# Kernel optimization log

Measured on AMD Instinct MI355X. Metric: run time of the kernel, lower is better.

Reference implementation:

```python
import math
import jax, jax.numpy as jnp
from jax import lax
import numpy as np

D_MODEL = 1024
BATCH = 8
SEQ = 2048
DEPTH = 2

D_FF = 2816
HALF_STEP = 0.5
N_MOD = 9
EPS = 1e-6

SB_HEADS = 4
SB_DIM = 64
SB_BLOCK = 128
SB_W = SB_HEADS * SB_DIM

GDN_HEADS = 4
GDN_DK = 128
GDN_DV = 128
GDN_CONV = 4
GDN_CHUNK = 64
GDN_WK = GDN_HEADS * GDN_DK
GDN_WV = GDN_HEADS * GDN_DV

HG_HEADS = 4
HG_DK = 64
HG_DV = 64
HG_CHUNK = 64
HG_WK = HG_HEADS * HG_DK
HG_WV = HG_HEADS * HG_DV

D_MIX = SB_W + GDN_WV + HG_WV
IN_SIZES = (SB_W, SB_W, SB_W, GDN_WK, GDN_WK, GDN_WV, GDN_WV, GDN_HEADS, GDN_HEADS,
            HG_WK, HG_WK, HG_WV, HG_WV)
D_IN = sum(IN_SIZES)
SPLITS = tuple(int(s) for s in np.cumsum(IN_SIZES)[:-1])


def _rms_norm(x, gain):
    x32 = x.astype(jnp.float32)
    y = x32 * lax.rsqrt(jnp.mean(x32 * x32, axis=-1, keepdims=True) + EPS)
    return (y * gain.astype(jnp.float32)).astype(x.dtype)


def _l2_normalize(x):
    x32 = x.astype(jnp.float32)
    return x32 * lax.rsqrt(jnp.sum(x32 * x32, axis=-1, keepdims=True) + EPS)


def _modulate(h, shift, scale):
    return h * (1.0 + scale[:, None, :]) + shift[:, None, :]


def _swiglu(h, w_in, w_out):
    gate, up = jnp.split(h @ w_in, 2, axis=-1)
    return (jax.nn.silu(gate) * up) @ w_out


def _causal_depthwise_conv(x, w):
    return lax.conv_general_dilated(
        x, w[:, None, :].astype(x.dtype), window_strides=(1,),
        padding=((GDN_CONV - 1, 0),), dimension_numbers=('NWC', 'WIO', 'NWC'),
        feature_group_count=x.shape[-1])


def _to_chunks(x, chunk):
    b, t, h = x.shape[:3]
    x = x.reshape((b, t // chunk, chunk, h) + x.shape[3:])
    x = jnp.moveaxis(x, 3, 2)
    return jnp.moveaxis(x, 1, 0)


def _from_chunks(o):
    n, b, h, c, e = o.shape
    return o.transpose(1, 0, 3, 2, 4).reshape(b, n * c, h, e)


def _stick_breaking_attention(q, k, v):
    seq, d = q.shape[1], q.shape[3]
    q = q.transpose(0, 2, 1, 3).astype(jnp.float32)
    k = k.transpose(0, 2, 1, 3).astype(jnp.float32)
    v = v.transpose(0, 2, 1, 3).astype(jnp.float32)
    scale = d ** -0.5
    outs = []
    for blk in range(seq // SB_BLOCK):
        start = blk * SB_BLOCK
        end = start + SB_BLOCK
        qb = q[:, :, start:end]
        kb = k[:, :, :end]
        vb = v[:, :, :end]
        z = jnp.einsum('bhtd,bhsd->bhts', qb, kb) * scale
        t_idx = start + jnp.arange(SB_BLOCK)[:, None]
        s_idx = jnp.arange(end)[None, :]
        causal = s_idx < t_idx
        log_keep = jnp.where(causal, -jax.nn.softplus(z), 0.0)
        between = lax.cumsum(log_keep, axis=3, reverse=True) - log_keep
        log_w = jnp.where(causal, jax.nn.log_sigmoid(z) + between, -jnp.inf)
        outs.append(jnp.einsum('bhts,bhsd->bhtd', jnp.exp(log_w), vb))
    o = jnp.concatenate(outs, axis=2)
    return o.transpose(0, 2, 1, 3)


def _gated_delta_rule(q, k, v, log_a, beta):
    c = GDN_CHUNK
    dk, dv = q.shape[-1], v.shape[-1]
    q, k, v = (_to_chunks(t, c) for t in (q, k, v))
    log_a = _to_chunks(log_a, c)
    beta = _to_chunks(beta, c)
    g = jnp.cumsum(log_a, axis=-1)
    incl = jnp.tril(jnp.ones((c, c), dtype=bool))
    strict = jnp.tril(jnp.ones((c, c), dtype=bool), k=-1)
    decay = jnp.exp(jnp.where(incl, g[..., :, None] - g[..., None, :], -jnp.inf))
    k_beta = k * beta[..., None]
    a_kk = jnp.where(strict, jnp.einsum('nbhcd,nbhsd->nbhcs', k_beta, k) * decay, 0.0)
    eye = jnp.eye(c, dtype=jnp.float32)
    rhs = jnp.concatenate([v * beta[..., None], k_beta * jnp.exp(g)[..., None]], axis=-1)
    sol = lax.linalg.triangular_solve(eye + a_kk, rhs, left_side=True, lower=True,
                                      unit_diagonal=True)
    u, w = sol[..., :dv], sol[..., dv:]
    a_qk = jnp.einsum('nbhcd,nbhsd->nbhcs', q, k) * decay
    q_dec = q * jnp.exp(g)[..., None]
    k_dec = k * jnp.exp(g[..., -1:] - g)[..., None]
    chunk_decay = jnp.exp(g[..., -1])

    def step(state, xs):
        u_c, w_c, a_c, qd_c, kd_c, cd_c = xs
        v_new = u_c - jnp.einsum('bhcd,bhde->bhce', w_c, state)
        o = jnp.einsum('bhcd,bhde->bhce', qd_c, state) + jnp.einsum('bhcs,bhse->bhce', a_c, v_new)
        state = state * cd_c[..., None, None] + jnp.einsum('bhcd,bhce->bhde', kd_c, v_new)
        return state, o

    state0 = jnp.zeros(q.shape[1:3] + (dk, dv), jnp.float32)
    _, o = lax.scan(step, state0, (u, w, a_qk, q_dec, k_dec, chunk_decay))
    return _from_chunks(o)


def _hgrn2_recurrence(q, k, v, log_f):
    c = HG_CHUNK
    dk, dv = q.shape[-1], v.shape[-1]
    q, k, v, log_f = (_to_chunks(t, c) for t in (q, k, v, log_f))
    b = jnp.cumsum(log_f, axis=-2)
    incl = jnp.tril(jnp.ones((c, c), dtype=bool))[:, :, None]

    def step(state, xs):
        q_c, k_c, v_c, b_c = xs
        pair = jnp.exp(jnp.where(incl, b_c[..., :, None, :] - b_c[..., None, :, :], -jnp.inf))
        attn = jnp.einsum('bhtd,bhtsd,bhsd->bhts', q_c, pair, k_c)
        b_last = b_c[..., -1:, :]
        o = (jnp.einsum('bhtd,bhde->bhte', q_c * jnp.exp(b_c), state)
             + jnp.einsum('bhts,bhse->bhte', attn, v_c))
        state = (jnp.exp(b_last[..., 0, :])[..., None] * state
                 + jnp.einsum('bhsd,bhse->bhde', k_c * jnp.exp(b_last - b_c), v_c))
        return state, o

    state0 = jnp.zeros(q.shape[1:3] + (dk, dv), jnp.float32)
    _, o = lax.scan(step, state0, (q, k, v, b))
    return _from_chunks(o)


def _hybrid_mixer(h, w_in, conv_w, A_log, dt_bias, sb_gain, gdn_gain, hg_gain, lower_bound, w_out):
    bsz, seq, _ = h.shape
    f32 = jnp.float32
    proj = h @ w_in
    (sb_q, sb_k, sb_v, gd_q, gd_k, gd_v, gd_z, gd_b, gd_a,
     hg_q, hg_f, hg_i, hg_g) = jnp.split(proj, SPLITS, axis=-1)

    def heads(t, n):
        return t.reshape(bsz, seq, n, -1)

    o_sb = _stick_breaking_attention(heads(sb_q, SB_HEADS), heads(sb_k, SB_HEADS),
                                     heads(sb_v, SB_HEADS))
    o_sb = _rms_norm(o_sb, sb_gain).reshape(bsz, seq, SB_W)

    qkv = jax.nn.silu(_causal_depthwise_conv(jnp.concatenate([gd_q, gd_k, gd_v], axis=-1), conv_w))
    gq, gk, gv = jnp.split(qkv, [GDN_WK, 2 * GDN_WK], axis=-1)
    gq = _l2_normalize(heads(gq, GDN_HEADS)) * (GDN_DK ** -0.5)
    gk = _l2_normalize(heads(gk, GDN_HEADS))
    gv = heads(gv, GDN_HEADS).astype(f32)
    beta = jax.nn.sigmoid(gd_b.astype(f32))
    log_a = -jnp.exp(A_log.astype(f32)) * jax.nn.softplus(gd_a.astype(f32) + dt_bias.astype(f32))
    o_gd = _gated_delta_rule(gq, gk, gv, log_a, beta)
    o_gd = (_rms_norm(o_gd, gdn_gain) * jax.nn.silu(heads(gd_z, GDN_HEADS).astype(f32)))
    o_gd = o_gd.reshape(bsz, seq, GDN_WV)

    lb = lower_bound.astype(f32)
    f_pre = hg_f.astype(f32)
    log_f = jnp.logaddexp(jnp.log(lb), jnp.log1p(-lb) + jax.nn.log_sigmoid(f_pre))
    k_in = (1.0 - lb) * jax.nn.sigmoid(-f_pre)
    q_c = jax.nn.silu(hg_q.astype(f32))
    o_hg = _hgrn2_recurrence(heads(q_c, HG_HEADS), heads(k_in, HG_HEADS),
                             heads(hg_i.astype(f32), HG_HEADS), heads(log_f, HG_HEADS))
    o_hg = (_rms_norm(o_hg, hg_gain) * jax.nn.silu(heads(hg_g, HG_HEADS).astype(f32)))
    o_hg = o_hg.reshape(bsz, seq, HG_WV)

    o = jnp.concatenate([o_sb.astype(f32), o_gd, o_hg], axis=-1).astype(h.dtype)
    return o @ w_out


def setup_inputs(seed: int = 0) -> dict:
    key = jax.random.key(seed)
    ks = jax.random.split(key, 24)

    def nrm(k, shape, scale):
        return jax.random.normal(k, shape, jnp.float32) * scale

    def gain(k, shape):
        return 1.0 + nrm(k, shape, 0.02)

    dt = jnp.exp(jax.random.uniform(ks[10], (DEPTH, GDN_HEADS), jnp.float32,
                                    minval=math.log(1e-3), maxval=math.log(1e-1)))
    return {
        'x': nrm(ks[0], (BATCH, SEQ, D_MODEL), 1.0),
        'c': nrm(ks[1], (BATCH, D_MODEL), 1.0),
        'ffn1_norm': gain(ks[2], (DEPTH, D_MODEL)),
        'ffn1_w_in': nrm(ks[3], (DEPTH, D_MODEL, 2 * D_FF), D_MODEL ** -0.5),
        'ffn1_w_out': nrm(ks[4], (DEPTH, D_FF, D_MODEL), D_FF ** -0.5),
        'mix_norm': gain(ks[5], (DEPTH, D_MODEL)),
        'mix_w_in': nrm(ks[6], (DEPTH, D_MODEL, D_IN), D_MODEL ** -0.5),
        'gdn_conv_w': nrm(ks[7], (DEPTH, GDN_CONV, GDN_WK * 2 + GDN_WV), GDN_CONV ** -0.5),
        'gdn_A_log': jnp.log(jax.random.uniform(ks[8], (DEPTH, GDN_HEADS), jnp.float32,
                                                minval=1.0, maxval=16.0)),
        'gdn_dt_bias': dt + jnp.log(-jnp.expm1(-dt)),
        'sb_out_norm': gain(ks[11], (DEPTH, SB_DIM)),
        'gdn_out_norm': gain(ks[12], (DEPTH, GDN_DV)),
        'hg_out_norm': gain(ks[13], (DEPTH, HG_DV)),
        'hg_lb_logits': nrm(ks[14], (DEPTH, HG_WK), 0.1),
        'mix_w_out': nrm(ks[15], (DEPTH, D_MIX, D_MODEL), D_MIX ** -0.5),
        'ffn2_norm': gain(ks[16], (DEPTH, D_MODEL)),
        'ffn2_w_in': nrm(ks[17], (DEPTH, D_MODEL, 2 * D_FF), D_MODEL ** -0.5),
        'ffn2_w_out': nrm(ks[18], (DEPTH, D_FF, D_MODEL), D_FF ** -0.5),
        'ada_w': nrm(ks[19], (DEPTH, D_MODEL, N_MOD * D_MODEL), 0.5 * D_MODEL ** -0.5),
        'ada_b': nrm(ks[20], (DEPTH, N_MOD * D_MODEL), 0.01),
        'final_norm': gain(ks[21], (D_MODEL,)),
    }


def reference(x, c, ffn1_norm, ffn1_w_in, ffn1_w_out, mix_norm, mix_w_in, gdn_conv_w,
              gdn_A_log, gdn_dt_bias, sb_out_norm, gdn_out_norm, hg_out_norm, hg_lb_logits,
              mix_w_out, ffn2_norm, ffn2_w_in, ffn2_w_out, ada_w, ada_b, final_norm):
    lb_cum = jnp.cumsum(jax.nn.softmax(hg_lb_logits.astype(jnp.float32), axis=0), axis=0)
    lower_bounds = lb_cum - lb_cum[0:1]
    c_act = jax.nn.silu(c)
    bsz = x.shape[0]
    for layer in range(DEPTH):
        mod = (c_act @ ada_w[layer] + ada_b[layer]).reshape(bsz, N_MOD, D_MODEL)
        m = [mod[:, i] for i in range(N_MOD)]
        h = _modulate(_rms_norm(x, ffn1_norm[layer]), m[0], m[1])
        x = x + HALF_STEP * m[2][:, None, :] * _swiglu(h, ffn1_w_in[layer], ffn1_w_out[layer])
        h = _modulate(_rms_norm(x, mix_norm[layer]), m[3], m[4])
        y = _hybrid_mixer(h, mix_w_in[layer], gdn_conv_w[layer], gdn_A_log[layer],
                          gdn_dt_bias[layer], sb_out_norm[layer], gdn_out_norm[layer],
                          hg_out_norm[layer], lower_bounds[layer], mix_w_out[layer])
        x = x + m[5][:, None, :] * y
        h = _modulate(_rms_norm(x, ffn2_norm[layer]), m[6], m[7])
        x = x + HALF_STEP * m[8][:, None, :] * _swiglu(h, ffn2_w_in[layer], ffn2_w_out[layer])
    return _rms_norm(x, final_norm)
```

## Files before the change

kernel.hip:

```cpp
#include <hip/hip_runtime.h>
#include <hip/hip_cooperative_groups.h>
#include <cstdio>
#include <cstdint>
namespace cg = cooperative_groups;
#ifndef PROBE
#define PROBE 0
#endif
__device__ __forceinline__ int tid_l() { int t = threadIdx.x; asm volatile("" : "+v"(t)); return t; }
namespace pg8 {
#define PG8_LAS __attribute__((address_space(3)))
typedef unsigned short bf16_t;
typedef short bf16x8 __attribute__((ext_vector_type(8)));
typedef float f32x4 __attribute__((ext_vector_type(4)));
typedef unsigned u32x4 __attribute__((ext_vector_type(4)));
constexpr int BM = 256, BK = 64, HALF = 128, HTB = HALF * BK * 2  , STAGE_BYTES = 8 * HTB, NXCD = 8, WGM = 8;

__host__ __device__ __forceinline__ int lds_byte(int r, int c) { const int st = (r >> 4) * 2 + (c >> 5), rr = r & 15, cc = c & 31, ob = rr * 64 + cc * 2; return st * 1024 + (ob ^ (((ob >> 9) & 1) << 5)); }
__host__ __device__ __forceinline__ void stage_rc(int b, int& R, int& C) { const int st = b / 1024, sb = b % 1024, swz = sb ^ (((sb >> 9) & 1) << 5); R = (st >> 1) * 16 + swz / 64; C = (st & 1) * 32 + (swz % 64) / 2; }
__host__ __device__ __forceinline__ int perm32(int rho) { const int n = rho >> 4, i = rho & 15; return 8 * (i >> 2) + 4 * n + (i & 3); }

struct Unit { int pm, pn; };
struct Gemm { const bf16_t* A; const bf16_t* Bt; int M, N, K; };

struct StaticOrder {
// ... 414 lines not shown
            const int idx = wave * 4 + q; const bool isQK = idx >= 16; const int ti = (idx >> 2) & 3, tj = idx & 3;
            f32x4 acc = (f32x4){0.f, 0.f, 0.f, 0.f};
            if (tj <= ti) {
                const LAS bf16* X = isQK ? Qb : Kb;
#pragma unroll
                for (int ks = 0; ks < 4; ++ks) { const bf16x8_t a = *(const LAS bf16x8_t*)(X + (16 * ti + c) * 136 + 32 * ks + 8 * g), bb = *(const LAS bf16x8_t*)(Kb + (16 * tj + c) * 136 + 32 * ks + 8 * g);
                    acc = __builtin_amdgcn_mfma_f32_16x16x32_bf16(a, bb, acc, 0, 0, 0); }
            }
#pragma unroll
            for (int i = 0; i < 4; ++i) { const int row = 16 * ti + 4 * g + i, col = 16 * tj + c;
                const float dec = (col <= row) ? __expf(s_g[row] - s_g[col]) : 0.f;
                if (isQK) AQK[((size_t)unit * 64 + row) * 64 + col] = (bf16)f2bf(dec * acc[i]);
                else Akk[col * 68 + row] = (col < row) ? s_beta[row] * dec * acc[i] : 0.f; }
        }
        LDS_BARRIER();
        if (wave < 4) {
            const bool isW = wave >= 2; const int col = tid_ & 127;
            const LAS bf16* src = isW ? Kb : Vb; bf16* dst = (isW ? Wg : Ug) + m0 * 512 + h * 128 + col;
            float X[64];
            int lz; asm volatile("v_mov_b32 %0, 0" : "=v"(lz));
            const LAS float* Ak = Akk + lz; const LAS float* sb_ = s_beta + lz; const LAS float* se_ = s_eg + lz;
#pragma unroll
            for (int i = 0; i < 64; ++i) { X[i] = sb_[i] * (isW ? se_[i] : 1.0f) * __uint_as_float((unsigned)src[i * 136 + col] << 16);
                if ((i & 7) == 7) asm volatile("" : "+v"(X[i - 7]), "+v"(X[i - 6]), "+v"(X[i - 5]), "+v"(X[i - 4]), "+v"(X[i - 3]), "+v"(X[i - 2]), "+v"(X[i - 1]), "+v"(X[i]) :: "memory"); }
#pragma unroll
            for (int j = 0; j < 63; ++j) {
                f32x4 arow[16];
#pragma unroll
                for (int i4 = (j >> 2) << 2; i4 < 64; i4 += 4) arow[i4 >> 2] = *(const LAS f32x4*)(Ak + j * 68 + i4);
                const float xj = X[j];
                *dst = (bf16)f2bf(xj); dst += 512; asm volatile("" : "+v"(dst));
                asm volatile("s_waitcnt lgkmcnt(0)" ::: "memory");
#pragma unroll
                for (int i4 = (j >> 2) << 2; i4 < 64; i4 += 4) { const f32x4 a = arow[i4 >> 2];
                    X[i4] -= a.x * xj; X[i4 + 1] -= a.y * xj; X[i4 + 2] -= a.z * xj; X[i4 + 3] -= a.w * xj; }
            }
            *dst = (bf16)f2bf(X[63]);
        } else {
            const int t2 = tid_ - 256;
            for (int idx = t2; idx < 64 * 64; idx += 256) { const int r = idx >> 6, dp = idx & 63; const unsigned u = *(const LAS unsigned*)(Qb + r * 136 + 2 * dp); const float e = s_eg[r];
                *(unsigned*)(QD + (m0 + r) * 512 + h * 128 + 2 * dp) = pk2(bflo(u) * e, bfhi(u) * e); }
            const int cc = t2 & 63; const float kd = __expf(s_g[63] - s_g[cc]);
            for (int d = t2 >> 6; d < 128; d += 4) KDT[((size_t)unit * 128 + d) * 64 + cc] = (bf16)f2bf(__uint_as_float((unsigned)Kb[cc * 136 + d] << 16) * kd);
            if (t2 == 0) CD[unit] = s_eg[63];
        }
        LDS_BARRIER();
    }
}

template <bool DUMMY>
__device__ __forceinline__ void gdn_scan_block(const Params& p, int l, int unit, LAS unsigned char* lds) {
    const int tid_ = tid_l(); const int w = __builtin_amdgcn_readfirstlane(tid_ >> 6), lane = tid_ & 63, g = lane >> 4, c = lane & 15;
    const int bh = unit >> 1, eh = unit & 1, b = bh >> 2, h = bh & 3, te = w & 3, rh = w >> 2;
    LAS bf16* ST = (LAS bf16*)lds; LAS bf16* Wb = ST + 64 * 136; LAS bf16* QDb = Wb + 64 * 136; LAS bf16* KDTb = QDb + 64 * 136;
    LAS bf16* AQb = KDTb + 128 * 72; LAS bf16* vnT = AQb + 64 * 72 + w * (16 * 72); LAS bf16* Ub = AQb + 64 * 72 + 8 * 16 * 72;
    const bf16* QD = (const bf16*)(p.ws + WS_QD); const bf16* Wg = (const bf16*)(p.ws + WS_W); const bf16* Ug = (const bf16*)(p.ws + WS_U);
    const bf16* KDT = (const bf16*)(p.ws + WS_KDT); const bf16* AQK = (const bf16*)(p.ws + WS_AQK); const float* CD = (const float*)(p.ws + WS_CD);
    bf16* Uraw = (bf16*)(p.ws + (DUMMY ? WS_KDT : WS_U));
    for (int i = tid_; i < 64 * 136 / 2; i += NTHR) ((LAS unsigned*)ST)[i] = 0u;
    f32x4 S[4];
#pragma unroll
    for (int j = 0; j < 4; ++j) S[j] = (f32x4){0.f, 0.f, 0.f, 0.f};
    u32x4 rW[2], rQ[2], rK[2], rA, rU; float cdn;
#define GDN_FETCH(n_) do { const size_t m0_ = (size_t)b * SEQ + (n_) * 64; const size_t unit_ = (size_t)bh * 32 + (n_); \
        _Pragma("unroll") for (int k_ = 0; k_ < 2; ++k_) { const int idx_ = tid_ + NTHR * k_; const size_t go_ = (m0_ + (idx_ >> 4)) * 512 + h * 128 + 8 * (idx_ & 15); \
            rW[k_] = *(const u32x4*)(Wg + go_); rQ[k_] = *(const u32x4*)(QD + go_); \
            rK[k_] = *(const u32x4*)(KDT + (unit_ * 128 + (idx_ >> 3)) * 64 + 8 * (idx_ & 7)); } \
        rU = *(const u32x4*)(Ug + (m0_ + (tid_ >> 3)) * 512 + h * 128 + 64 * eh + 8 * (tid_ & 7)); \
        rA = *(const u32x4*)(AQK + (unit_ * 64 + (tid_ >> 3)) * 64 + 8 * (tid_ & 7)); cdn = CD[unit_]; } while (0)
#define LDSFENCE() asm volatile("s_waitcnt lgkmcnt(0)" ::: "memory")
    GDN_FETCH(0);
    for (int n = 0; n < 32; ++n) {
        const size_t m0 = (size_t)b * SEQ + n * 64;
#pragma unroll
        for (int k = 0; k < 2; ++k) { const int idx = tid_ + NTHR * k; const int lo = (idx >> 4) * 136 + 8 * (idx & 15);
            *(LAS u32x4*)(Wb + lo) = rW[k]; *(LAS u32x4*)(QDb + lo) = rQ[k];
            *(LAS u32x4*)(KDTb + (idx >> 3) * 72 + 8 * (idx & 7)) = rK[k]; }
        *(LAS u32x4*)(Ub + (tid_ >> 3) * 72 + 8 * (tid_ & 7)) = rU;
        *(LAS u32x4*)(AQb + (tid_ >> 3) * 72 + 8 * (tid_ & 7)) = rA;
        const float cd = cdn;
        LDS_BARRIER();
        if (n + 1 < 32) GDN_FETCH(n + 1);
        bf16x8_t stf[4], af[4][4];
#pragma unroll
        for (int ks = 0; ks < 4; ++ks) stf[ks] = *(const LAS bf16x8_t*)(ST + (16 * te + c) * 136 + 32 * ks + 8 * g);
#pragma unroll
        for (int tc = 0; tc < 4; ++tc)
#pragma unroll
            for (int ks = 0; ks < 4; ++ks) af[tc][ks] = *(const LAS bf16x8_t*)(Wb + (16 * tc + c) * 136 + 32 * ks + 8 * g);
        float uv[4][4];
#pragma unroll
        for (int tc = 0; tc < 4; ++tc)
#pragma unroll
            for (int i = 0; i < 4; ++i) uv[tc][i] = __uint_as_float((unsigned)Ub[(16 * tc + 4 * g + i) * 72 + 16 * te + c] << 16);
        LDSFENCE();
#pragma unroll
        for (int tc = 0; tc < 4; ++tc) {
            f32x4 acc = (f32x4){0.f, 0.f, 0.f, 0.f};
#pragma unroll
            for (int ks = 0; ks < 4; ++ks) acc = __builtin_amdgcn_mfma_f32_16x16x32_bf16(af[tc][ks], stf[ks], acc, 0, 0, 0);
            u32x2 o; o.x = pk2(uv[tc][0] - acc[0], uv[tc][1] - acc[1]); o.y = pk2(uv[tc][2] - acc[2], uv[tc][3] - acc[3]);
            *(LAS u32x2*)(vnT + c * 72 + 16 * tc + 4 * g) = o;
        }
        bf16x8_t vf[2], qf[2][2];
#pragma unroll
        for (int t2 = 0; t2 < 2; ++t2)
#pragma unroll
            for (int ks = 0; ks < 4; ++ks) af[t2][ks] = *(const LAS bf16x8_t*)(QDb + (16 * (2 * rh + t2) + c) * 136 + 32 * ks + 8 * g);
#pragma unroll
        for (int t2 = 0; t2 < 2; ++t2)
#pragma unroll
            for (int ks = 0; ks < 2; ++ks) qf[t2][ks] = *(const LAS bf16x8_t*)(AQb + (16 * (2 * rh + t2) + c) * 72 + 32 * ks + 8 * g);
#pragma unroll
        for (int ks = 0; ks < 2; ++ks) vf[ks] = *(const LAS bf16x8_t*)(vnT + c * 72 + 32 * ks + 8 * g);
        LDSFENCE();
        f32x4 ot[2];
#pragma unroll
        for (int t2 = 0; t2 < 2; ++t2) {
            f32x4 acc = (f32x4){0.f, 0.f, 0.f, 0.f};
#pragma unroll
            for (int ks = 0; ks < 4; ++ks) acc = __builtin_amdgcn_mfma_f32_16x16x32_bf16(af[t2][ks], stf[ks], acc, 0, 0, 0);
#pragma unroll
            for (int ks = 0; ks < 2; ++ks) acc = __builtin_amdgcn_mfma_f32_16x16x32_bf16(qf[t2][ks], vf[ks], acc, 0, 0, 0);
            ot[t2] = acc;
        }
#pragma unroll
        for (int t2 = 0; t2 < 2; ++t2)
#pragma unroll
            for (int i = 0; i < 4; ++i) Uraw[(m0 + 16 * (2 * rh + t2) + 4 * g + i) * 512 + h * 128 + 64 * eh + 16 * te + c] = (bf16)f2bf(ot[t2][i]);
        bf16x8_t kf[4][2];
#pragma unroll
        for (int j = 0; j < 4; ++j)
#pragma unroll
            for (int ks = 0; ks < 2; ++ks) kf[j][ks] = *(const LAS bf16x8_t*)(KDTb + (16 * (4 * rh + j) + c) * 72 + 32 * ks + 8 * g);
        LDSFENCE();
#pragma unroll
        for (int j = 0; j < 4; ++j) {
            f32x4 acc = S[j] * cd;
#pragma unroll
            for (int ks = 0; ks < 2; ++ks) acc = __builtin_amdgcn_mfma_f32_16x16x32_bf16(kf[j][ks], vf[ks], acc, 0, 0, 0);
            S[j] = acc;
        }
        LDS_BARRIER();
#pragma unroll
        for (int j = 0; j < 4; ++j) { u32x2 o; o.x = pk2(S[j][0], S[j][1]); o.y = pk2(S[j][2], S[j][3]);
            *(LAS u32x2*)(ST + (16 * te + c) * 136 + 16 * (4 * rh + j) + 4 * g) = o; }
        LDS_BARRIER();
    }
#undef LDSFENCE
#undef GDN_FETCH
}

__device__ __forceinline__ void hgrn_scan_block(const Params& p, int l, int unit, LAS unsigned char* lds) {
    const int tid_ = tid_l(); const int w = __builtin_amdgcn_readfirstlane(tid_ >> 6), lane = tid_ & 63, tt = (lane >> 1) & 15, dd = lane & 1;
    const int bh = unit >> 2, dq = unit & 3, b = bh >> 2, h = bh & 3; const size_t m0 = (size_t)b * SEQ;
    LAS float* coef = (LAS float*)lds + w * (16 * 8);
    LAS float* part = (LAS float*)(lds + 4096);
    LAS bf16* vst = (LAS bf16*)(lds + 4096 + 65536);
    LAS bf16* qst = vst + 2 * 128 * 64;
    LAS bf16* fst = qst + 2 * 128 * 16;
    const bf16* PROJ = (const bf16*)(p.ws + WS_PROJ);
    bf16* OUT = dq == 0 ? (bf16*)(p.ws + WS_H) + m0 * D + 768 + h * 64 + lane
              : (dq == 3 ? (bf16*)(p.ws + WS_P3) : (bf16*)(p.ws + WS_OMIX) + (size_t)(dq - 1) * M * 256) + m0 * 256 + h * 64 + lane;
    const int opitch = dq ? 256 : D;
    const int dcol = h * 64 + 16 * dq + 2 * w + dd;
    float lb = 0.f;
    if (l == 1) lb = 1.0f / (1.0f + expf(p.in[13][dcol] - p.in[13][256 + dcol]));
    f32x2 S2 = (f32x2){0.f, 0.f};
    u32x4 rv[2], rq;
    const bf16* gq = PROJ + m0 * NPROJ + (tid_ < 256 ? PC_HQ : PC_HF) + h * 64 + 16 * dq + 8 * (tid_ & 1);
#define HG_FETCH(sg_) do { const size_t t0_ = (size_t)(sg_) * 128; \
        _Pragma("unroll") for (int k_ = 0; k_ < 2; ++k_) { const int idx_ = tid_ + NTHR * k_; rv[k_] = *(const u32x4*)(PROJ + (m0 + t0_ + (idx_ >> 3)) * NPROJ + PC_HI + h * 64 + 8 * (idx_ & 7)); } \
        rq = *(const u32x4*)(gq + (t0_ + ((tid_ & 255) >> 1)) * NPROJ); } while (0)
#define HG_STAGE(sb_) do { \
        _Pragma("unroll") for (int k_ = 0; k_ < 2; ++k_) { const int idx_ = tid_ + NTHR * k_; *(LAS u32x4*)(vst + (sb_) * 128 * 64 + (idx_ >> 3) * 64 + 8 * (idx_ & 7)) = rv[k_]; } \
        *(LAS u32x4*)((tid_ < 256 ? qst : fst) + (sb_) * 128 * 16 + ((tid_ & 255) >> 1) * 16 + 8 * (tid_ & 1)) = rq; } while (0)
    unsigned ypend[2] = {0u, 0u};
    HG_FETCH(0);
    HG_STAGE(0);
    LDS_BARRIER();
    for (int sg = 0; sg < SEQ / 128; ++sg) {
        const int sb = sg & 1;
        if (sg + 1 < SEQ / 128) HG_FETCH(sg + 1);
        for (int g8 = 0; g8 < 8; ++g8) {
            const int grp = sg * 8 + g8, buf = grp & 1, r0 = g8 * 16;
            if (grp > 0) {
#pragma unroll
                for (int k = 0; k < 2; ++k) OUT[(size_t)((grp - 1) * 16 + 2 * w + k) * opitch] = (bf16)ypend[k];
            }
            {   const float hq = __uint_as_float((unsigned)qst[sb * 128 * 16 + (r0 + tt) * 16 + 2 * w + dd] << 16), fp = __uint_as_float((unsigned)fst[sb * 128 * 16 + (r0 + tt) * 16 + 2 * w + dd] << 16);
                const float en = __expf(-fabsf(fp)), rd = __builtin_amdgcn_rcpf(1.0f + en), sg_ = fp >= 0.f ? rd : en * rd, sn = fp >= 0.f ? en * rd : rd;
                LAS float* cr = coef + tt * 8 + dd;
                if (lane < 32) { cr[0] = lb + (1.0f - lb) * sg_; cr[2] = (1.0f - lb) * sn; cr[4] = silu(hq); } }
            unsigned vraw[16];
#pragma unroll
            for (int s = 0; s < 16; ++s) vraw[s] = vst[sb * 128 * 64 + (r0 + s) * 64 + lane];
            float pacc[16];
            f32x4 ca[16]; f32x2 cb[16];
#pragma unroll
            for (int s = 0; s < 16; ++s) { ca[s] = ((const LAS f32x4*)(coef + s * 8))[0]; cb[s] = ((const LAS f32x2*)(coef + s * 8))[2]; }
#pragma unroll
            for (int s = 0; s < 16; ++s) {
                const float vv = __uint_as_float(vraw[s] << 16); const f32x2 v2 = (f32x2){vv, vv};
                S2 = S2 * (f32x2){ca[s].x, ca[s].y} + (f32x2){ca[s].z, ca[s].w} * v2;
                const f32x2 p2 = cb[s] * S2;
                pacc[s] = p2.x + p2.y;
            }
#pragma unroll
            for (int s = 0; s < 16; ++s) part[((buf * 8 + w) * 16 + s) * 64 + lane] = pacc[s];
            LDS_BARRIER();
#pragma unroll
            for (int k = 0; k < 2; ++k) { const int s = 2 * w + k; float o = 0.f;
#pragma unroll
                for (int ww = 0; ww < 8; ++ww) o += part[((buf * 8 + ww) * 16 + s) * 64 + lane];
                ypend[k] = f2bf(o); }
        }
        if (sg + 1 < SEQ / 128) { HG_STAGE(sb ^ 1); LDS_BARRIER(); }
    }
#pragma unroll
    for (int k = 0; k < 2; ++k) OUT[(size_t)((SEQ / 16 - 1) * 16 + 2 * w + k) * opitch] = (bf16)ypend[k];
#undef HG_STAGE
#undef HG_FETCH
}

__device__ __forceinline__ void sb_tile_wave(const Params& p, int l, int task, int lane) {
    const bf16* PROJ = (const bf16*)(p.ws + WS_PROJ); const bf16* VT = (const bf16*)(p.ws + WS_VT); bf16* O = (bf16*)(p.ws + WS_H);
    const int bh = task >> 7, qt = task & 127, b = bh >> 2, h = bh & 3, t0 = qt * 16, g = lane >> 4, c = lane & 15;
    const size_t mb = (size_t)b * SEQ;
    bf16x8_t qfrag[2];
#pragma unroll
    for (int ks = 0; ks < 2; ++ks) qfrag[ks] = *(const bf16x8_t*)(PROJ + (mb + t0 + c) * NPROJ + PC_SBQ + h * 64 + 32 * ks + 8 * g);
    f32x4 oacc[4];
#pragma unroll
    for (int dt = 0; dt < 4; ++dt) oacc[dt] = (f32x4){0.f, 0.f, 0.f, 0.f};
    float carry = 0.f;
    const int tq = t0 + c;
    for (int kb = (t0 + 14) >> 5; kb >= 0; --kb) {
        const int k0 = 32 * kb;
        float w[2][4];
#pragma unroll
        for (int jj = 0; jj < 2; ++jj) {
            const int j = 1 - jj;
            f32x4 acc = (f32x4){0.f, 0.f, 0.f, 0.f};
#pragma unroll
            for (int ks = 0; ks < 2; ++ks) { const bf16x8_t kf = *(const bf16x8_t*)(PROJ + (mb + k0 + 16 * j + c) * NPROJ + PC_SBK + h * 64 + 32 * ks + 8 * g);
                acc = __builtin_amdgcn_mfma_f32_16x16x32_bf16(kf, qfrag[ks], acc, 0, 0, 0); }
            float lk[4], ls[4]; bool valid[4];
#pragma unroll
            for (int i = 0; i < 4; ++i) { const float z = acc[i] * 0.125f; valid[i] = (k0 + 16 * j + 4 * g + i) < tq;
                const float sp = fmaxf(z, 0.f) + __logf(1.0f + __expf(-fabsf(z))); lk[i] = valid[i] ? -sp : 0.f; ls[i] = z - sp; }
            const float suf2 = lk[3], suf1 = lk[3] + lk[2], suf0 = suf1 + lk[1], T = suf0 + lk[0];
            const float T1 = __shfl_down(T, 16), T2 = __shfl_down(T, 32), T3 = __shfl_down(T, 48);
            const float E = (g < 3 ? T1 : 0.f) + (g < 2 ? T2 : 0.f) + (g < 1 ? T3 : 0.f);
            const float Ttot = __shfl(T + E, c);
            const float base = carry + E;
            w[j][0] = valid[0] ? __expf(ls[0] + base + suf0) : 0.f; w[j][1] = valid[1] ? __expf(ls[1] + base + suf1) : 0.f;
            w[j][2] = valid[2] ? __expf(ls[2] + base + suf2) : 0.f; w[j][3] = valid[3] ? __expf(ls[3] + base) : 0.f;
            carry += Ttot;
        }
        u32x4 pu; pu.x = pk2(w[0][0], w[0][1]); pu.y = pk2(w[0][2], w[0][3]); pu.z = pk2(w[1][0], w[1][1]); pu.w = pk2(w[1][2], w[1][3]);
        const bf16x8_t pfrag = __builtin_bit_cast(bf16x8_t, pu);
#pragma unroll
        for (int dt = 0; dt < 4; ++dt) { const bf16* vr = VT + ((size_t)bh * 64 + 16 * dt + c) * SEQ + k0 + 4 * g;
            const u32x2 v0 = *(const u32x2*)vr, v1 = *(const u32x2*)(vr + 16);
            u32x4 vu; vu.x = v0.x; vu.y = v0.y; vu.z = v1.x; vu.w = v1.y;
            oacc[dt] = __builtin_amdgcn_mfma_f32_16x16x32_bf16(__builtin_bit_cast(bf16x8_t, vu), pfrag, oacc[dt], 0, 0, 0); }
        if (__all(carry < -90.0f)) break;
    }
    float ss = 0.f;
#pragma unroll
    for (int dt = 0; dt < 4; ++dt) ss += (oacc[dt][0] * oacc[dt][0] + oacc[dt][1] * oacc[dt][1]) + (oacc[dt][2] * oacc[dt][2] + oacc[dt][3] * oacc[dt][3]);
    ss += __shfl_xor(ss, 16); ss += __shfl_xor(ss, 32);
    const float r = __builtin_amdgcn_rsqf(ss * (1.0f / 64.0f) + EPS);
#pragma unroll
    for (int dt = 0; dt < 4; ++dt) { const f32x4 gn = *(const f32x4*)(p.in[10] + l * 64 + 16 * dt + 4 * g);
        u32x2 o; o.x = pk2(oacc[dt][0] * r * gn.x, oacc[dt][1] * r * gn.y); o.y = pk2(oacc[dt][2] * r * gn.z, oacc[dt][3] * r * gn.w);
        *(u32x2*)(O + (mb + tq) * D + h * 64 + 16 * dt + 4 * g) = o; }
}

__device__ __forceinline__ void phase_scan(const Params& p, int l, LAS unsigned char* lds) {
    if (blockIdx.x < 64) { gdn_scan_block<false>(p, l, blockIdx.x, lds);
#if PROBE == 4
        gdn_scan_block<true>(p, l, blockIdx.x, lds);
#endif
    } else if (blockIdx.x < 192) { hgrn_scan_block(p, l, blockIdx.x - 64, lds);
#if PROBE == 5
        LDS_BARRIER(); hgrn_scan_block(p, l, blockIdx.x - 64, lds);
#endif
    }
    const int tid_ = tid_l(); const int lane = tid_ & 63;
    unsigned* ctr = (unsigned*)(p.ws + WS_TASK) + 64 * l;
    for (;;) {
        unsigned t = 0u;
        if (lane == 0) t = __hip_atomic_fetch_add(ctr, 1u, __ATOMIC_RELAXED, __HIP_MEMORY_SCOPE_AGENT);
        const int task = __builtin_amdgcn_readfirstlane((int)t);
        if (task >= 4096) break;
        sb_tile_wave(p, l, task, lane);
#if PROBE == 6
        sb_tile_wave(p, l, task, lane);
#endif
    }
}

__device__ __forceinline__ void phase_post(const Params& p, int l) {
    const int tid_ = tid_l(); const int wave = __builtin_amdgcn_readfirstlane(tid_ >> 6), lane = tid_ & 63;
    const int gw = blockIdx.x * NWAVES + wave, NGW = gridDim.x * NWAVES;
    const bf16* PROJ = (const bf16*)(p.ws + WS_PROJ); const bf16* P1 = (const bf16*)(p.ws + WS_OMIX); const bf16* Uraw = (const bf16*)(p.ws + WS_U); bf16* O = (bf16*)(p.ws + WS_H);
    const f32x2 gg = *(const f32x2*)(p.in[11] + l * 128 + 2 * lane);
    const f32x4 hg = *(const f32x4*)(p.in[12] + l * 64 + ((4 * lane) & 63));
    for (int m = gw; m < M; m += NGW) {
        unsigned uo[4], uz[4];
#pragma unroll
        for (int h = 0; h < 4; ++h) { uo[h] = *(const unsigned*)(Uraw + (size_t)m * 512 + h * 128 + 2 * lane); uz[h] = *(const unsigned*)(PROJ + (size_t)m * NPROJ + PC_GZ + h * 128 + 2 * lane); }
        const u32x2 a0 = *(const u32x2*)(O + (size_t)m * D + 768 + 4 * lane), a1 = *(const u32x2*)(P1 + (size_t)m * 256 + 4 * lane), a2 = *(const u32x2*)(P1 + ((size_t)M + m) * 256 + 4 * lane), a3 = *(const u32x2*)((const bf16*)(p.ws + WS_P3) + (size_t)m * 256 + 4 * lane), ug = *(const u32x2*)(PROJ + (size_t)m * NPROJ + PC_HG + 4 * lane);
#pragma unroll
        for (int h = 0; h < 4; ++h) { const float o0 = bflo(uo[h]), o1 = bfhi(uo[h]);
            const float r = __builtin_amdgcn_rsqf(wave_sum_fast(o0 * o0 + o1 * o1) * (1.0f / 128.0f) + EPS);
            *(unsigned*)(O + (size_t)m * D + 256 + h * 128 + 2 * lane) = pk2(o0 * r * gg.x * silu(bflo(uz[h])), o1 * r * gg.y * silu(bfhi(uz[h]))); }
        const float x0 = (bflo(a0.x) + bflo(a1.x)) + (bflo(a2.x) + bflo(a3.x)), x1 = (bfhi(a0.x) + bfhi(a1.x)) + (bfhi(a2.x) + bfhi(a3.x)), x2 = (bflo(a0.y) + bflo(a1.y)) + (bflo(a2.y) + bflo(a3.y)), x3 = (bfhi(a0.y) + bfhi(a1.y)) + (bfhi(a2.y) + bfhi(a3.y));
        float ss = (x0 * x0 + x1 * x1) + (x2 * x2 + x3 * x3);
        ss += dpp_mov<0xB1>(ss); ss += dpp_mov<0x4E>(ss); ss += dpp_mov<0x141>(ss); ss += dpp_mov<0x140>(ss);
        const float r = __builtin_amdgcn_rsqf(ss * (1.0f / 64.0f) + EPS);
        u32x2 wv; wv.x = pk2(x0 * r * hg.x * silu(bflo(ug.x)), x1 * r * hg.y * silu(bfhi(ug.x))); wv.y = pk2(x2 * r * hg.z * silu(bflo(ug.y)), x3 * r * hg.w * silu(bfhi(ug.y)));
        *(u32x2*)(O + (size_t)m * D + 768 + 4 * lane) = wv;
    }
}

#define RLX_AGENT __ATOMIC_RELAXED, __HIP_MEMORY_SCOPE_AGENT
#define XB_TMO      128
#define XB_XCNT(j)  (256  + 64 * (j))
#define XB_XSUB(j)  (1280 + 64 * (j))
#define XB_XGEN(j)  (2304 + 64 * (j))
#define XB_TOP      3328
#define XB_TOPGEN   3392
#define XCD_BAR_WORDS 3456
#define XB_SPIN_CAP (1u << 18)

__device__ __forceinline__ unsigned xb_ld(unsigned* p)              { return __hip_atomic_load(p, __ATOMIC_RELAXED, __HIP_MEMORY_SCOPE_AGENT); }
__device__ __forceinline__ unsigned xb_add(unsigned* p, unsigned v) { return __hip_atomic_fetch_add(p, v, __ATOMIC_RELAXED, __HIP_MEMORY_SCOPE_AGENT); }
__device__ __forceinline__ unsigned xb_xcc_id() { return (unsigned)__builtin_amdgcn_s_getreg((3 << 11) | 20) & 0xFu; }
#define XB_SPIN(cond, bar) do { unsigned _sp = 0; while (cond) { __builtin_amdgcn_s_sleep(1); \
    if ((++_sp & 255u) == 0u) { if (xb_ld(&(bar)[XB_TMO])) break; if (_sp > XB_SPIN_CAP) { atomicAdd(&(bar)[XB_TMO], 1u); break; } } } } while (0)

struct XcdBarrier {
    unsigned* bar; unsigned x;
    volatile LAS unsigned* st;
};

__device__ __forceinline__ XcdBarrier xcd_barrier_post(unsigned* bar, volatile LAS unsigned* st) {
    XcdBarrier b; b.bar = bar; b.x = xb_xcc_id(); b.st = st;
    if (threadIdx.x == 0) (void)xb_add(&bar[XB_XCNT(b.x)], 1u);
    return b;
}
__device__ __forceinline__ void xcd_barrier_complete(unsigned* bar, unsigned x, unsigned& nloc, unsigned& nx) {
    const unsigned G = gridDim.x * gridDim.y * gridDim.z;
    unsigned sum, cnt, mine, sp = 0u;
    for (;;) {
        sum = 0u; cnt = 0u; mine = 0u;
#pragma unroll
        for (unsigned j = 0; j < 16; ++j) { const unsigned c = xb_ld(&bar[XB_XCNT(j)]); sum += c; cnt += (c > 0u) ? 1u : 0u; mine = (j == x) ? c : mine; }
        if (sum == G) break;
        __builtin_amdgcn_s_sleep(1);
        if ((++sp & 255u) == 0u) { if (xb_ld(&bar[XB_TMO])) break; if (sp > XB_SPIN_CAP) { atomicAdd(&bar[XB_TMO], 1u); break; } }
    }
    nloc = mine > 0u ? mine : 1u; nx = cnt > 0u ? cnt : 1u;
}

__device__ __forceinline__ void xcd_barrier(const XcdBarrier& b) {
    asm volatile("s_waitcnt vmcnt(0)" ::: "memory");
    __syncthreads();
    if (threadIdx.x == 0) {
        unsigned* bar = b.bar;
        __builtin_amdgcn_s_waitcnt(0);
        unsigned nloc = b.st[0], nx = b.st[1];
        if (nloc == 0u) { xcd_barrier_complete(bar, b.x, nloc, nx); b.st[0] = nloc; b.st[1] = nx; }
        const unsigned old = xb_add(&bar[XB_XSUB(b.x)], 1u);
        const unsigned gen = old / nloc;
        if (old + 1u == (gen + 1u) * nloc) {
            __builtin_amdgcn_fence(__ATOMIC_RELEASE, "agent");
            asm volatile("s_waitcnt vmcnt(0)" ::: "memory");
            const unsigned og = xb_add(&bar[XB_TOP], 1u);
            const unsigned tg = og / nx;
            if (og + 1u == (tg + 1u) * nx) xb_add(&bar[XB_TOPGEN], 1u);
            else XB_SPIN(xb_ld(&bar[XB_TOPGEN]) == tg, bar);
            __builtin_amdgcn_fence(__ATOMIC_ACQUIRE, "agent");
            xb_add(&bar[XB_XGEN(b.x)], 1u);
            asm volatile("s_waitcnt vmcnt(0)" ::: "memory");
        } else {
            XB_SPIN(xb_ld(&bar[XB_XGEN(b.x)]) == gen, bar);
            __builtin_amdgcn_fence(__ATOMIC_ACQUIRE, "agent");
            asm volatile("s_waitcnt vmcnt(0)" ::: "memory");
        }
    }
    __syncthreads();
}

__global__ void __launch_bounds__(NTHR, 2) fwd_megakernel(Params p) {
    extern __shared__ __attribute__((aligned(16))) unsigned char lds_raw[];
    LAS unsigned char* lds = (LAS unsigned char*)lds_raw;
    cg::grid_group grid = cg::this_grid();
#define GRID_SYNC() do { asm volatile("s_waitcnt vmcnt(0) lgkmcnt(0)" ::: "memory"); grid.sync(); __builtin_amdgcn_fence(__ATOMIC_ACQUIRE, "agent"); asm volatile("s_waitcnt vmcnt(0)" ::: "memory"); } while (0)
    unsigned char* ws = p.ws;
    volatile LAS unsigned* bst = (volatile LAS unsigned*)(lds + LDS_BYTES - 16);
    if (threadIdx.x == 0) { bst[0] = 0u; bst[1] = 0u; }
    __syncthreads();
    const XcdBarrier xbar = xcd_barrier_post((unsigned*)(ws + WS_BAR), bst);
#define XSYNC() xcd_barrier(xbar)
    const float* MOD = (const float*)(ws + WS_MOD);
    bf16* H = (bf16*)(ws + WS_H); bf16* ACT = (bf16*)(ws + WS_PROJ); bf16* PROJ = (bf16*)(ws + WS_PROJ);
    float* X = p.out;

    phase_ada(p, lds);
    phase_convert(p, 0, lds);
    GRID_SYNC();
    for (int l = 0; l < 2; ++l) {
        const float* modl = MOD + (size_t)l * 8 * NMODC;
        const float* Xin = (l == 0) ? p.in[0] : X;
        if (l == 1) phase_convert(p, 1, lds);
        phase_norm<false>(Xin, p.in[2] + l * D, modl + 0 * D, modl + 1 * D, H, nullptr, nullptr, lds);
        XSYNC();
        { pg8::Gemm g{H, (const bf16*)(ws + WS_W1IN), M, 2 * DFF, D}; pg8::StaticOrder S; S.init(M, 2 * DFF, gridDim.x, blockIdx.x);
          pg8::EpiSwiglu E{ACT, DFF}; pg8::gemm_phase<pg8::EpiSwiglu, pg8::StaticOrder, true, true>(lds, g, S, E); }
        XSYNC();
#if PROBE == 7
        { pg8::Gemm g{H, (const bf16*)(ws + WS_W1IN), M, 2 * DFF, D}; pg8::StaticOrder S; S.init(M, 2 * DFF, gridDim.x, blockIdx.x);
          pg8::EpiSwiglu E{ACT, DFF}; pg8::gemm_phase<pg8::EpiSwiglu, pg8::StaticOrder, true, true>(lds, g, S, E); }
        XSYNC();
#endif
        { pg8::Gemm g{ACT, (const bf16*)(ws + WS_W1OUT), M, D, DFF}; pg8::StaticOrder S; S.init(M, D, gridDim.x, blockIdx.x);
          pg8::EpiResid E{Xin, X, modl + 2 * D, NMODC, 0.5f}; pg8::gemm_phase<pg8::EpiResid, pg8::StaticOrder, true, true>(lds, g, S, E); }
        XSYNC();
        phase_norm<true>(X, p.in[5] + l * D, modl + 3 * D, modl + 4 * D, H, p.in[6] + (size_t)l * 1024 * DIN, (float*)(ws + WS_BA), lds);
        XSYNC();
        { pg8::Gemm g{H, (const bf16*)(ws + WS_WMI), M, NPROJ, D}; pg8::StaticOrder S; S.init(M, NPROJ, gridDim.x, blockIdx.x);
          pg8::EpiBf16Plain E{PROJ, NPROJ}; pg8::gemm_phase<pg8::EpiBf16Plain, pg8::StaticOrder, true, true>(lds, g, S, E); }
        XSYNC();
#if PROBE == 8
        { pg8::Gemm g{H, (const bf16*)(ws + WS_WMI), M, NPROJ, D}; pg8::StaticOrder S; S.init(M, NPROJ, gridDim.x, blockIdx.x);
          pg8::EpiBf16Plain E{PROJ, NPROJ}; pg8::gemm_phase<pg8::EpiBf16Plain, pg8::StaticOrder, true, true>(lds, g, S, E); }
        XSYNC();
#endif
        phase_prep(p, l, lds);
        XSYNC();
#if PROBE == 2
        phase_prep(p, l, lds);
        XSYNC();
#endif
#if PROBE == 3
        XSYNC(); XSYNC(); XSYNC(); XSYNC(); XSYNC(); XSYNC(); XSYNC(); XSYNC();
#endif
        phase_scan(p, l, lds);
        XSYNC();
#if PROBE == 1
        phase_scan(p, l, lds);
        XSYNC();
#endif
        phase_post(p, l);
        XSYNC();
        { pg8::Gemm g{H, (const bf16*)(ws + WS_WMO), M, D, D}; pg8::StaticOrder S; S.init(M, D, gridDim.x, blockIdx.x);
          pg8::EpiResid E{X, X, modl + 5 * D, NMODC, 1.0f}; pg8::gemm_phase<pg8::EpiResid, pg8::StaticOrder, true, true>(lds, g, S, E); }
        XSYNC();
        phase_norm<false>(X, p.in[15] + l * D, modl + 6 * D, modl + 7 * D, H, nullptr, nullptr, lds);
        XSYNC();
        { pg8::Gemm g{H, (const bf16*)(ws + WS_W2IN), M, 2 * DFF, D}; pg8::StaticOrder S; S.init(M, 2 * DFF, gridDim.x, blockIdx.x);
          pg8::EpiSwiglu E{ACT, DFF}; pg8::gemm_phase<pg8::EpiSwiglu, pg8::StaticOrder, true, true>(lds, g, S, E); }
        XSYNC();
        { pg8::Gemm g{ACT, (const bf16*)(ws + WS_W2OUT), M, D, DFF}; pg8::StaticOrder S; S.init(M, D, gridDim.x, blockIdx.x);
          pg8::EpiResid E{X, X, modl + 8 * D, NMODC, 0.5f}; pg8::gemm_phase<pg8::EpiResid, pg8::StaticOrder, true, true>(lds, g, S, E); }
        XSYNC();
    }
    phase_final(X, p.in[20]);
}

extern "C" void kernel_launch(void* const* d_in, const int* in_sizes, int n_in, void* d_out, int out_size, void* d_ws, size_t ws_size, hipStream_t stream) {
    static int grid = 0;
    if (grid == 0) {
        if (n_in != 21 || out_size != M * D || ws_size < WS_END) { fprintf(stderr, "kernel_launch: unexpected shapes: n_in %d out %d ws %zu (need %zu)\n", n_in, out_size, ws_size, (size_t)WS_END); grid = -1; return; }
        int dev = 0, cus = 0, per_cu = 0;
        hipGetDevice(&dev);
        hipDeviceGetAttribute(&cus, hipDeviceAttributeMultiprocessorCount, dev);
        hipFuncSetAttribute((const void*)fwd_megakernel, hipFuncAttributeMaxDynamicSharedMemorySize, LDS_BYTES);
        hipOccupancyMaxActiveBlocksPerMultiprocessor(&per_cu, (const void*)fwd_megakernel, NTHR, LDS_BYTES);
        if (per_cu < 1) { fprintf(stderr, "kernel_launch: occupancy query says %d blocks per CU\n", per_cu); per_cu = 1; }
        grid = cus * 1;
        (void)hipGetLastError();
    }
    if (grid < 0) return;
    hipMemsetAsync((char*)d_ws + WS_MOD, 0, ZERO_BYTES, stream);
    Params p{};
    for (int i = 0; i < 21; ++i) p.in[i] = (const float*)d_in[i];
    p.out = (float*)d_out; p.ws = (unsigned char*)d_ws;
    void* args[] = {&p};
    hipError_t e = hipLaunchCooperativeKernel((const void*)fwd_megakernel, dim3(grid), dim3(NTHR), args, LDS_BYTES, stream);
    if (e != hipSuccess) fprintf(stderr, "cooperative launch failed: %s (grid %d)\n", hipGetErrorString(e), grid);
}
```

Before: 2.371 ms.

## Rework HGRN2 scan to use four waves with 32-step groups and 4-dim state per lane

The HGRN2 scan block now runs the recurrence on only four of its eight waves. Each lane carries four key dimensions instead of two, and each barrier-separated group covers 32 timesteps instead of 16. This halves the number of LDS barriers and shrinks the cross-wave partial-sum reduction from eight partials to four per output. The cost is that half the waves sit idle during the compute phase, and each active wave does more serial work and uses more registers (32 partials, 8 pending outputs). PROBE==9 duplicate-norm timing hooks are also added, but they are compiled out by default.

```diff
diff --git a/kernel.hip b/kernel.hip
--- a/kernel.hip
+++ b/kernel.hip
@@ -590,21 +590,21 @@
 }
 
 __device__ __forceinline__ void hgrn_scan_block(const Params& p, int l, int unit, LAS unsigned char* lds) {
-    const int tid_ = tid_l(); const int w = __builtin_amdgcn_readfirstlane(tid_ >> 6), lane = tid_ & 63, tt = (lane >> 1) & 15, dd = lane & 1;
+    const int tid_ = tid_l(); const int w = __builtin_amdgcn_readfirstlane(tid_ >> 6), lane = tid_ & 63, tt = lane >> 2, dd = lane & 3;
     const int bh = unit >> 2, dq = unit & 3, b = bh >> 2, h = bh & 3; const size_t m0 = (size_t)b * SEQ;
-    LAS float* coef = (LAS float*)lds + w * (16 * 8);
-    LAS float* part = (LAS float*)(lds + 4096);
-    LAS bf16* vst = (LAS bf16*)(lds + 4096 + 65536);
+    LAS float* coef = (LAS float*)lds + (w & 3) * (32 * 12);
+    LAS float* part = (LAS float*)(lds + 8192);
+    LAS bf16* vst = (LAS bf16*)(lds + 8192 + 65536);
     LAS bf16* qst = vst + 2 * 128 * 64;
     LAS bf16* fst = qst + 2 * 128 * 16;
     const bf16* PROJ = (const bf16*)(p.ws + WS_PROJ);
     bf16* OUT = dq == 0 ? (bf16*)(p.ws + WS_H) + m0 * D + 768 + h * 64 + lane
               : (dq == 3 ? (bf16*)(p.ws + WS_P3) : (bf16*)(p.ws + WS_OMIX) + (size_t)(dq - 1) * M * 256) + m0 * 256 + h * 64 + lane;
     const int opitch = dq ? 256 : D;
-    const int dcol = h * 64 + 16 * dq + 2 * w + dd;
+    const int dcol = h * 64 + 16 * dq + 4 * (w & 3) + dd;
     float lb = 0.f;
     if (l == 1) lb = 1.0f / (1.0f + expf(p.in[13][dcol] - p.in[13][256 + dcol]));
-    f32x2 S2 = (f32x2){0.f, 0.f};
+    f32x2 S2[2]; S2[0] = (f32x2){0.f, 0.f}; S2[1] = (f32x2){0.f, 0.f};
     u32x4 rv[2], rq;
     const bf16* gq = PROJ + m0 * NPROJ + (tid_ < 256 ? PC_HQ : PC_HF) + h * 64 + 16 * dq + 8 * (tid_ & 1);
 #define HG_FETCH(sg_) do { const size_t t0_ = (size_t)(sg_) * 128; \
@@ -613,50 +613,62 @@
 #define HG_STAGE(sb_) do { \
         _Pragma("unroll") for (int k_ = 0; k_ < 2; ++k_) { const int idx_ = tid_ + NTHR * k_; *(LAS u32x4*)(vst + (sb_) * 128 * 64 + (idx_ >> 3) * 64 + 8 * (idx_ & 7)) = rv[k_]; } \
         *(LAS u32x4*)((tid_ < 256 ? qst : fst) + (sb_) * 128 * 16 + ((tid_ & 255) >> 1) * 16 + 8 * (tid_ & 1)) = rq; } while (0)
-    unsigned ypend[2] = {0u, 0u};
+    unsigned ypend[8] = {0u, 0u, 0u, 0u, 0u, 0u, 0u, 0u};
     HG_FETCH(0);
     HG_STAGE(0);
     LDS_BARRIER();
     for (int sg = 0; sg < SEQ / 128; ++sg) {
         const int sb = sg & 1;
         if (sg + 1 < SEQ / 128) HG_FETCH(sg + 1);
-        for (int g8 = 0; g8 < 8; ++g8) {
-            const int grp = sg * 8 + g8, buf = grp & 1, r0 = g8 * 16;
-            if (grp > 0) {
-#pragma unroll
-                for (int k = 0; k < 2; ++k) OUT[(size_t)((grp - 1) * 16 + 2 * w + k) * opitch] = (bf16)ypend[k];
+        for (int g4 = 0; g4 < 4; ++g4) {
+            const int grp = sg * 4 + g4, buf = grp & 1, r0 = g4 * 32;
+            if (w < 4) {
+                if (grp > 0) {
+#pragma unroll
+                    for (int k = 0; k < 8; ++k) OUT[(size_t)((grp - 1) * 32 + 8 * w + k) * opitch] = (bf16)ypend[k];
+                }
+#pragma unroll
+                for (int hh = 0; hh < 2; ++hh) {
+                    const int tq = tt + 16 * hh;
+                    const float hq = __uint_as_float((unsigned)qst[sb * 128 * 16 + (r0 + tq) * 16 + 4 * w + dd] << 16), fp = __uint_as_float((unsigned)fst[sb * 128 * 16 + (r0 + tq) * 16 + 4 * w + dd] << 16);
+                    const float en = __expf(-fabsf(fp)), rd = __builtin_amdgcn_rcpf(1.0f + en), sg_ = fp >= 0.f ? rd : en * rd, sn = fp >= 0.f ? en * rd : rd;
+                    LAS float* cr = coef + tq * 12 + dd;
+                    cr[0] = lb + (1.0f - lb) * sg_; cr[4] = (1.0f - lb) * sn; cr[8] = silu(hq); }
+                float pacc[32];
+#pragma unroll
+                for (int hs = 0; hs < 4; ++hs) {
+                    unsigned vraw[8];
+#pragma unroll
+                    for (int s = 0; s < 8; ++s) vraw[s] = vst[sb * 128 * 64 + (r0 + 8 * hs + s) * 64 + lane];
+                    f32x4 cf[8], ck[8], cq[8];
+#pragma unroll
+                    for (int s = 0; s < 8; ++s) { const LAS f32x4* cs = (const LAS f32x4*)(coef + (8 * hs + s) * 12); cf[s] = cs[0]; ck[s] = cs[1]; cq[s] = cs[2]; }
+#pragma unroll
+                    for (int s = 0; s < 8; ++s) {
+                        const float vv = __uint_as_float(vraw[s] << 16); const f32x2 v2 = (f32x2){vv, vv};
+                        S2[0] = S2[0] * (f32x2){cf[s].x, cf[s].y} + (f32x2){ck[s].x, ck[s].y} * v2; S2[1] = S2[1] * (f32x2){cf[s].z, cf[s].w} + (f32x2){ck[s].z, ck[s].w} * v2;
+                        const f32x2 p2 = (f32x2){cq[s].x, cq[s].y} * S2[0] + (f32x2){cq[s].z, cq[s].w} * S2[1];
+                        pacc[8 * hs + s] = p2.x + p2.y;
+                    }
+                }
+#pragma unroll
+                for (int s = 0; s < 32; ++s) part[((buf * 4 + w) * 32 + s) * 64 + lane] = pacc[s];
             }
-            {   const float hq = __uint_as_float((unsigned)qst[sb * 128 * 16 + (r0 + tt) * 16 + 2 * w + dd] << 16), fp = __uint_as_float((unsigned)fst[sb * 128 * 16 + (r0 + tt) * 16 + 2 * w + dd] << 16);
-                const float en = __expf(-fabsf(fp)), rd = __builtin_amdgcn_rcpf(1.0f + en), sg_ = fp >= 0.f ? rd : en * rd, sn = fp >= 0.f ? en * rd : rd;
-                LAS float* cr = coef + tt * 8 + dd;
-                if (lane < 32) { cr[0] = lb + (1.0f - lb) * sg_; cr[2] = (1.0f - lb) * sn; cr[4] = silu(hq); } }
-            unsigned vraw[16];
-#pragma unroll
-            for (int s = 0; s < 16; ++s) vraw[s] = vst[sb * 128 * 64 + (r0 + s) * 64 + lane];
-            float pacc[16];
-            f32x4 ca[16]; f32x2 cb[16];
-#pragma unroll
-            for (int s = 0; s < 16; ++s) { ca[s] = ((const LAS f32x4*)(coef + s * 8))[0]; cb[s] = ((const LAS f32x2*)(coef + s * 8))[2]; }
-#pragma unroll
-            for (int s = 0; s < 16; ++s) {
-                const float vv = __uint_as_float(vraw[s] << 16); const f32x2 v2 = (f32x2){vv, vv};
-                S2 = S2 * (f32x2){ca[s].x, ca[s].y} + (f32x2){ca[s].z, ca[s].w} * v2;
-                const f32x2 p2 = cb[s] * S2;
-                pacc[s] = p2.x + p2.y;
+            LDS_BARRIER();
+            if (w < 4) {
+#pragma unroll
+                for (int k = 0; k < 8; ++k) { const int s = 8 * w + k; float o = 0.f;
+#pragma unroll
+                    for (int ww = 0; ww < 4; ++ww) o += part[((buf * 4 + ww) * 32 + s) * 64 + lane];
+                    ypend[k] = f2bf(o); }
             }
-#pragma unroll
-            for (int s = 0; s < 16; ++s) part[((buf * 8 + w) * 16 + s) * 64 + lane] = pacc[s];
-            LDS_BARRIER();
-#pragma unroll
-            for (int k = 0; k < 2; ++k) { const int s = 2 * w + k; float o = 0.f;
-#pragma unroll
-                for (int ww = 0; ww < 8; ++ww) o += part[((buf * 8 + ww) * 16 + s) * 64 + lane];
-                ypend[k] = f2bf(o); }
         }
         if (sg + 1 < SEQ / 128) { HG_STAGE(sb ^ 1); LDS_BARRIER(); }
     }
-#pragma unroll
-    for (int k = 0; k < 2; ++k) OUT[(size_t)((SEQ / 16 - 1) * 16 + 2 * w + k) * opitch] = (bf16)ypend[k];
+    if (w < 4) {
+#pragma unroll
+        for (int k = 0; k < 8; ++k) OUT[(size_t)((SEQ / 32 - 1) * 32 + 8 * w + k) * opitch] = (bf16)ypend[k];
+    }
 #undef HG_STAGE
 #undef HG_FETCH
 }
@@ -856,6 +868,9 @@
         const float* Xin = (l == 0) ? p.in[0] : X;
         if (l == 1) phase_convert(p, 1, lds);
         phase_norm<false>(Xin, p.in[2] + l * D, modl + 0 * D, modl + 1 * D, H, nullptr, nullptr, lds);
+#if PROBE == 9
+        phase_norm<false>(Xin, p.in[2] + l * D, modl + 0 * D, modl + 1 * D, H, nullptr, nullptr, lds);
+#endif
         XSYNC();
         { pg8::Gemm g{H, (const bf16*)(ws + WS_W1IN), M, 2 * DFF, D}; pg8::StaticOrder S; S.init(M, 2 * DFF, gridDim.x, blockIdx.x);
           pg8::EpiSwiglu E{ACT, DFF}; pg8::gemm_phase<pg8::EpiSwiglu, pg8::StaticOrder, true, true>(lds, g, S, E); }
@@ -869,6 +884,9 @@
           pg8::EpiResid E{Xin, X, modl + 2 * D, NMODC, 0.5f}; pg8::gemm_phase<pg8::EpiResid, pg8::StaticOrder, true, true>(lds, g, S, E); }
         XSYNC();
         phase_norm<true>(X, p.in[5] + l * D, modl + 3 * D, modl + 4 * D, H, p.in[6] + (size_t)l * 1024 * DIN, (float*)(ws + WS_BA), lds);
+#if PROBE == 9
+        phase_norm<true>(X, p.in[5] + l * D, modl + 3 * D, modl + 4 * D, H, p.in[6] + (size_t)l * 1024 * DIN, (float*)(ws + WS_BA), lds);
+#endif
         XSYNC();
         { pg8::Gemm g{H, (const bf16*)(ws + WS_WMI), M, NPROJ, D}; pg8::StaticOrder S; S.init(M, NPROJ, gridDim.x, blockIdx.x);
           pg8::EpiBf16Plain E{PROJ, NPROJ}; pg8::gemm_phase<pg8::EpiBf16Plain, pg8::StaticOrder, true, true>(lds, g, S, E); }
@@ -899,6 +917,9 @@
           pg8::EpiResid E{X, X, modl + 5 * D, NMODC, 1.0f}; pg8::gemm_phase<pg8::EpiResid, pg8::StaticOrder, true, true>(lds, g, S, E); }
         XSYNC();
         phase_norm<false>(X, p.in[15] + l * D, modl + 6 * D, modl + 7 * D, H, nullptr, nullptr, lds);
+#if PROBE == 9
+        phase_norm<false>(X, p.in[15] + l * D, modl + 6 * D, modl + 7 * D, H, nullptr, nullptr, lds);
+#endif
         XSYNC();
         { pg8::Gemm g{H, (const bf16*)(ws + WS_W2IN), M, 2 * DFF, D}; pg8::StaticOrder S; S.init(M, 2 * DFF, gridDim.x, blockIdx.x);
           pg8::EpiSwiglu E{ACT, DFF}; pg8::gemm_phase<pg8::EpiSwiglu, pg8::StaticOrder, true, true>(lds, g, S, E); }
```

Measured after the change: 2.318 ms. 1.02x faster.
